# Kernel optimization log

Measured on AMD Instinct MI355X. Metric: run time of the kernel, lower is better.

Reference implementation:

```python
"""Two-layer hybrid decoder trunk with parallel head groups (Hymba-style).

Each layer is one mixer sub-layer. The normalised residual stream is adaLN-modulated by a
per-sequence conditioning vector c. A single combined input projection feeds two parallel
head groups:
  * group A: RWKV-7 time mixing (8 heads x 64) with data-dependent vector decay and a
    generalised delta-rule state update;
  * group B: forgetting attention, FoX (8 heads x 64): causal softmax attention with a
    cumulative log-forget-gate bias, evaluated over 128-query blocks.
The projection also produces a SiLU gate path of the full mixing width (Mamba-style). Branch
outputs are concatenated over head groups, multiplied by the SiLU gate, and passed through a
single output projection. The residual update is DeepNorm post-LN:
  x <- LN(alpha * x + (1 + gate_c) * sublayer(x)).

Inputs:
  x : (BATCH, SEQ, D_MODEL) float32
  c : (BATCH, D_MODEL) float32
  per-layer parameters stacked on a leading DEPTH axis.
Output:
  (BATCH, SEQ, D_MODEL)
"""
import jax, jax.numpy as jnp
from jax import lax

D_MODEL = 1024
BATCH = 2
SEQ = 16384
DEPTH = 2

HEAD_DIM = 64
RWKV_WIDTH = D_MODEL // 2
FOX_WIDTH = D_MODEL - RWKV_WIDTH
MIX_WIDTH = RWKV_WIDTH + FOX_WIDTH
RWKV_HEADS = RWKV_WIDTH // HEAD_DIM
FOX_HEADS = FOX_WIDTH // HEAD_DIM
DECAY_LORA = 64
ICLR_LORA = 64
Q_BLOCK = 128
LN_EPS = 1e-5
GN_EPS = 64e-5
DEEPNORM_ALPHA = (2 * DEPTH) ** 0.25
DEEPNORM_BETA = (8 * DEPTH) ** -0.25

RW_R0 = 0
RW_K0 = RW_R0 + RWKV_WIDTH
RW_V0 = RW_K0 + RWKV_WIDTH
RW_WD0 = RW_V0 + RWKV_WIDTH
RW_AD0 = RW_WD0 + DECAY_LORA
RW_END = RW_AD0 + ICLR_LORA
FX_Q0 = RW_END
FX_K0 = FX_Q0 + FOX_WIDTH
FX_V0 = FX_K0 + FOX_WIDTH
FX_F0 = FX_V0 + FOX_WIDTH
FX_END = FX_F0 + FOX_HEADS
GATE0 = FX_END
P_TOTAL = GATE0 + MIX_WIDTH


def _layer_norm(x, g, b, eps=LN_EPS):
    x32 = x.astype(jnp.float32)
    mu = jnp.mean(x32, axis=-1, keepdims=True)
    var = jnp.mean(jnp.square(x32 - mu), axis=-1, keepdims=True)
    return ((x32 - mu) * lax.rsqrt(var + eps)).astype(x.dtype) * g + b


def _rwkv7_scan(r, decay, k, v, kk, kka):
    """RWKV-7 recurrence. All inputs (B, T, H, N) float32.
    S_t = S_{t-1} diag(w_t) - (S_{t-1} kk_t)(kk_t*a_t)^T + v_t k_t^T ;  y_t = S_t r_t
    S: (B, H, N_v, N_k)."""
    B, T, H, N = r.shape

    def step(S, inp):
        r_t, w_t, k_t, v_t, kk_t, b_t = inp
        sa = jnp.einsum('bhvk,bhk->bhv', S, kk_t)
        S = (S * w_t[:, :, None, :]
             - sa[..., None] * b_t[:, :, None, :]
             + v_t[..., None] * k_t[:, :, None, :])
        y = jnp.einsum('bhvk,bhk->bhv', S, r_t)
        return S, y

    S0 = jnp.zeros((B, H, N, N), jnp.float32)
    xs = (jnp.moveaxis(r, 1, 0), jnp.moveaxis(decay, 1, 0), jnp.moveaxis(k, 1, 0),
          jnp.moveaxis(v, 1, 0), jnp.moveaxis(kk, 1, 0), jnp.moveaxis(kka, 1, 0))
    _, ys = lax.scan(step, S0, xs)
    return jnp.moveaxis(ys, 0, 1)


def _fox_attention(q, k, v, log_f):
    """Forgetting attention. q,k,v: (B, T, H, D); log_f: (B, T, H) float32.
    logit[t,s] = q_t.k_s/sqrt(D) + sum_{s<j<=t} log f_j, causal; swept in Q_BLOCK query blocks."""
    B, T, H, D = q.shape
    qh = q.transpose(0, 2, 1, 3)
    kh = k.transpose(0, 2, 1, 3)
    vh = v.transpose(0, 2, 1, 3)
    cum = jnp.cumsum(log_f, axis=1).transpose(0, 2, 1)
    key_pos = jnp.arange(T)
    scale = D ** -0.5

    def block(i):
        start = i * Q_BLOCK
        qb = lax.dynamic_slice_in_dim(qh, start, Q_BLOCK, axis=2)
        cb = lax.dynamic_slice_in_dim(cum, start, Q_BLOCK, axis=2)
        s = (jnp.einsum('bhqd,bhkd->bhqk', qb, kh).astype(jnp.float32) * scale
             + cb[..., None] - cum[:, :, None, :])
        q_pos = start + jnp.arange(Q_BLOCK)
        s = jnp.where(q_pos[:, None] >= key_pos[None, :], s, -jnp.inf)
        p = jax.nn.softmax(s, axis=-1)
        return jnp.einsum('bhqk,bhkd->bhqd', p.astype(vh.dtype), vh)

    out = lax.map(block, jnp.arange(T // Q_BLOCK))
    return out.transpose(1, 0, 3, 2, 4).reshape(B, T, H * D)


def _hybrid_layer(x, c, w_ada, b_ada, w_in, rwkv_mix, w0, w_up, a0, a_up, k_k, k_a, r_k,
                  gn_g, gn_b, fox_bf, w_out, ln_g, ln_b):
    B, T, _ = x.shape
    mod = c @ w_ada + b_ada
    shift, scale, gate = jnp.split(mod, 3, axis=-1)
    h = x * (1.0 + scale[:, None, :]) + shift[:, None, :]

    proj = h @ w_in

    rw = proj[..., :RW_END]
    rw_prev = jnp.pad(rw, ((0, 0), (1, 0), (0, 0)))[:, :-1]
    rw = rw + (rw_prev - rw) * rwkv_mix
    hs = (B, T, RWKV_HEADS, HEAD_DIM)
    r = rw[..., RW_R0:RW_K0].astype(jnp.float32)
    k = rw[..., RW_K0:RW_V0].astype(jnp.float32)
    v = rw[..., RW_V0:RW_WD0].astype(jnp.float32)
    w_low = rw[..., RW_WD0:RW_AD0].astype(jnp.float32)
    a_low = rw[..., RW_AD0:RW_END].astype(jnp.float32)
    w_log = -jax.nn.softplus(-(w0 + jnp.tanh(w_low) @ w_up)) - 0.5
    decay = jnp.exp(-jnp.exp(w_log))
    a = jax.nn.sigmoid(a0 + a_low @ a_up)
    kk = (k * k_k).reshape(hs)
    kk = kk / jnp.maximum(jnp.sqrt(jnp.sum(kk * kk, axis=-1, keepdims=True)), 1e-12)
    k = k * (1.0 + (a - 1.0) * k_a)
    r_h, k_h, v_h, a_h = r.reshape(hs), k.reshape(hs), v.reshape(hs), a.reshape(hs)
    y_a = _rwkv7_scan(r_h, decay.reshape(hs), k_h, v_h, kk, kk * a_h)
    mu = jnp.mean(y_a, axis=-1, keepdims=True)
    var = jnp.mean(jnp.square(y_a - mu), axis=-1, keepdims=True)
    y_a = ((y_a - mu) * lax.rsqrt(var + GN_EPS)).reshape(B, T, RWKV_WIDTH) * gn_g + gn_b
    bonus = jnp.sum(r_h * k_h * r_k.reshape(RWKV_HEADS, HEAD_DIM), axis=-1, keepdims=True) * v_h
    y_a = (y_a + bonus.reshape(B, T, RWKV_WIDTH)).astype(x.dtype)

    fs = (B, T, FOX_HEADS, HEAD_DIM)
    q_f = proj[..., FX_Q0:FX_K0].reshape(fs)
    k_f = proj[..., FX_K0:FX_V0].reshape(fs)
    v_f = proj[..., FX_V0:FX_F0].reshape(fs)
    log_f = jax.nn.log_sigmoid(proj[..., FX_F0:FX_END].astype(jnp.float32) + fox_bf)
    y_b = _fox_attention(q_f, k_f, v_f, log_f).astype(x.dtype)

    g_path = jax.nn.silu(proj[..., GATE0:P_TOTAL])
    y = jnp.concatenate([y_a, y_b], axis=-1) * g_path
    out = y @ w_out

    return _layer_norm(DEEPNORM_ALPHA * x + (1.0 + gate[:, None, :]) * out, ln_g, ln_b)


def setup_inputs(seed: int = 0) -> dict:
    key = jax.random.key(seed)
    ks = jax.random.split(key, 24)
    f32 = jnp.float32
    nrm = lambda k, shape, s: (jax.random.normal(k, shape, f32) * s)

    x = jax.random.normal(ks[0], (BATCH, SEQ, D_MODEL), f32)
    c = jax.random.normal(ks[1], (BATCH, D_MODEL), f32)
    emb_ln_g = 1.0 + nrm(ks[2], (D_MODEL,), 0.02)
    emb_ln_b = nrm(ks[3], (D_MODEL,), 0.02)

    w_ada = nrm(ks[4], (DEPTH, D_MODEL, 3 * D_MODEL), 0.1 * D_MODEL ** -0.5)
    b_ada = nrm(ks[5], (DEPTH, 3 * D_MODEL), 0.01)
    col_scale = (jnp.ones((P_TOTAL,), f32)
                 .at[RW_V0:RW_WD0].set(DEEPNORM_BETA)
                 .at[FX_V0:FX_F0].set(DEEPNORM_BETA))
    w_in = nrm(ks[6], (DEPTH, D_MODEL, P_TOTAL), D_MODEL ** -0.5) * col_scale
    rwkv_mix = jax.random.uniform(ks[7], (DEPTH, RW_END), f32)
    w0 = jax.random.uniform(ks[8], (DEPTH, RWKV_WIDTH), f32, -6.0, -1.0)
    w_up = nrm(ks[9], (DEPTH, DECAY_LORA, RWKV_WIDTH), 0.1 * DECAY_LORA ** -0.5)
    a0 = nrm(ks[10], (DEPTH, RWKV_WIDTH), 0.1)
    a_up = nrm(ks[11], (DEPTH, ICLR_LORA, RWKV_WIDTH), 0.1 * ICLR_LORA ** -0.5)
    k_k = 0.85 + nrm(ks[12], (DEPTH, RWKV_WIDTH), 0.02)
    k_a = 1.0 + nrm(ks[13], (DEPTH, RWKV_WIDTH), 0.02)
    r_k = nrm(ks[14], (DEPTH, RWKV_WIDTH), 0.1)
    gn_g = 1.0 + nrm(ks[15], (DEPTH, RWKV_WIDTH), 0.02)
    gn_b = nrm(ks[16], (DEPTH, RWKV_WIDTH), 0.02)
    fox_bf = 3.0 + nrm(ks[17], (DEPTH, FOX_HEADS), 0.5)
    w_out = nrm(ks[18], (DEPTH, MIX_WIDTH, D_MODEL), MIX_WIDTH ** -0.5) * DEEPNORM_BETA
    ln_g = 1.0 + nrm(ks[19], (DEPTH, D_MODEL), 0.02)
    ln_b = nrm(ks[20], (DEPTH, D_MODEL), 0.02)
    return {"x": x, "c": c, "emb_ln_g": emb_ln_g, "emb_ln_b": emb_ln_b,
            "w_ada": w_ada, "b_ada": b_ada, "w_in": w_in, "rwkv_mix": rwkv_mix,
            "w0": w0, "w_up": w_up, "a0": a0, "a_up": a_up, "k_k": k_k, "k_a": k_a,
            "r_k": r_k, "gn_g": gn_g, "gn_b": gn_b, "fox_bf": fox_bf, "w_out": w_out,
            "ln_g": ln_g, "ln_b": ln_b}


def reference(x, c, emb_ln_g, emb_ln_b, w_ada, b_ada, w_in, rwkv_mix, w0, w_up, a0, a_up,
              k_k, k_a, r_k, gn_g, gn_b, fox_bf, w_out, ln_g, ln_b):
    h = _layer_norm(x, emb_ln_g, emb_ln_b)
    for l in range(DEPTH):
        h = _hybrid_layer(h, c, w_ada[l], b_ada[l], w_in[l], rwkv_mix[l], w0[l], w_up[l],
                          a0[l], a_up[l], k_k[l], k_a[l], r_k[l], gn_g[l], gn_b[l],
                          fox_bf[l], w_out[l], ln_g[l], ln_b[l])
    return h
```

## Files before the change

kernel.hip:

```cpp
#include <hip/hip_runtime.h>
#include <cstdio>
#include <cstdint>
namespace pg8 {
#define PG8_LAS __attribute__((address_space(3)))
typedef unsigned short bf16_t;
typedef short bf16x8 __attribute__((ext_vector_type(8)));
typedef float f32x4 __attribute__((ext_vector_type(4)));
typedef unsigned u32x4 __attribute__((ext_vector_type(4)));
constexpr int BM = 256, BK = 64, HALF = 128, HTB = HALF * BK * 2  , STAGE_BYTES = 8 * HTB, NXCD = 8, WGM = 8;

__host__ __device__ __forceinline__ int lds_byte(int r, int c) { const int st = (r >> 4) * 2 + (c >> 5), rr = r & 15, cc = c & 31, ob = rr * 64 + cc * 2; return st * 1024 + (ob ^ (((ob >> 9) & 1) << 5)); }
__host__ __device__ __forceinline__ void stage_rc(int b, int& R, int& C) { const int st = b / 1024, sb = b % 1024, swz = sb ^ (((sb >> 9) & 1) << 5); R = (st >> 1) * 16 + swz / 64; C = (st & 1) * 32 + (swz % 64) / 2; }
__host__ __device__ __forceinline__ int perm32(int rho) { const int n = rho >> 4, i = rho & 15; return 8 * (i >> 2) + 4 * n + (i & 3); }

struct Unit { int pm, pn; };
struct Gemm { const bf16_t* A; const bf16_t* Bt; int M, N, K; };

struct StaticOrder {
    int nM, nN, nwg, G, c;
    __host__ __device__ void init(int M, int N, int G_, int c_) { nM = M / BM; nN = N / BM; nwg = nM * nN; G = G_; c = c_; }
    __host__ __device__ bool next(int i, Unit& u) const {
        const long L = (long)i * G + c; if (L >= nwg) return false;
        int wgid = (int)L; { const int q = nwg / NXCD, r = nwg % NXCD, xcd = wgid % NXCD, off = wgid / NXCD; wgid = (xcd < r ? xcd * (q + 1) : r * (q + 1) + (xcd - r) * q) + off; }
        const int nig = WGM * nN, gid = wgid / nig, fm = gid * WGM, gsz = (nM - fm) < WGM ? (nM - fm) : WGM;
// ... 39 lines not shown
                    *(u32x4*)(rowp + bj * HALF) = w; } }
    }
};

template <class Epi, class Sched, bool ALIGN_EPI = false, bool SP2 = false>
__device__ __forceinline__ void gemm_phase(PG8_LAS unsigned char* lds, const Gemm g, const Sched& S, const Epi& E) {
    int tid = threadIdx.x; asm volatile("" : "+v"(tid));
    const int wid = __builtin_amdgcn_readfirstlane(tid >> 6), lane = tid & 63, wr = wid >> 2, wc = wid & 3, fr = lane & 15, fq = lane >> 4;
    const int K = g.K, nt = K / BK;
    unsigned voffA[2], voffB[2];
#pragma unroll
    for (int i = 0; i < 2; ++i) { int R, C; stage_rc(tid * 16 + i * 8192, R, C); const int Rb = Epi::PERM ? ((R & ~31) + perm32(R & 31)) : R;
        voffA[i] = (unsigned)(R * K + C) * 2u; voffB[i] = (unsigned)(Rb * K + C) * 2u; }
    const size_t kstep = (size_t)(BK * 2);
    const size_t hstep = (size_t)HALF * K * 2;
    const size_t tstep = 2 * hstep;
    const unsigned ldsw = (unsigned)wid * 1024u;
    const int aoff = lds_byte(wr * 64 + fr, fq * 8), boff = lds_byte(wc * 32 + fr, fq * 8);
#define PG8_SA(b, h) (((b) * 2 + (h)) * HTB)
#define PG8_SB(b, h) ((4 + (b) * 2 + (h)) * HTB)
#define PG8_STAGE(bufoff, gbase, voff) do { _Pragma("unroll") for (int _i = 0; _i < 2; ++_i) \
        __builtin_amdgcn_global_load_lds((const unsigned*)((const char*)(gbase) + (voff)[_i]), (PG8_LAS unsigned*)(lds + (bufoff) + ldsw + _i * 8192), 16, 0, 0); } while (0)
#define PG8_LDA(dst, b, h) do { _Pragma("unroll") for (int m = 0; m < 4; ++m) _Pragma("unroll") for (int k = 0; k < 2; ++k) dst[m][k] = *(const PG8_LAS bf16x8*)(lds + PG8_SA(b, h) + aoff + m * 2048 + k * 1024); } while (0)
#define PG8_LDB(dst, b, h) do { _Pragma("unroll") for (int n = 0; n < 2; ++n) _Pragma("unroll") for (int k = 0; k < 2; ++k) dst[n][k] = *(const PG8_LAS bf16x8*)(lds + PG8_SB(b, h) + boff + n * 2048 + k * 1024); } while (0)
#define PG8_MMA(ai, bj, At, Bt) do { __builtin_amdgcn_s_setprio(1); _Pragma("unroll") for (int m = 0; m < 4; ++m) _Pragma("unroll") for (int n = 0; n < 2; ++n) _Pragma("unroll") for (int k = 0; k < 2; ++k) \
        acc[ai][bj][m][n] = __builtin_amdgcn_mfma_f32_16x16x32_bf16(Bt[n][k], At[m][k], acc[ai][bj][m][n], 0, 0, 0); __builtin_amdgcn_s_setprio(0); } while (0)
#define PG8_WAIT_V(n) asm volatile("s_waitcnt vmcnt(" #n ")" ::: "memory")
#define PG8_WAIT_L(n) asm volatile("s_waitcnt lgkmcnt(" #n ")" ::: "memory")
#define PG8_BAR __builtin_amdgcn_s_barrier()
#define PG8_SCHED __builtin_amdgcn_sched_barrier(0)
    Unit cur, nxt; int ui = 0;
    if (!S.next(0, cur)) return;
    f32x4 acc[2][2][4][2];
#pragma unroll
    for (int a = 0; a < 2; ++a)
#pragma unroll
        for (int b = 0; b < 2; ++b)
#pragma unroll
            for (int m = 0; m < 4; ++m)
#pragma unroll
                for (int n = 0; n < 2; ++n) acc[a][b][m][n] = (f32x4){0.f, 0.f, 0.f, 0.f};
    bf16x8 At[4][2], B0[2][2], B1[2][2];
    const char* cA = (const char*)g.A + (size_t)cur.pm * tstep; const char* cB = (const char*)g.Bt + (size_t)cur.pn * tstep;
    S.a_ready(cur);
    if constexpr (SP2) {
        PG8_STAGE(PG8_SB(0, 0), cB, voffB); PG8_STAGE(PG8_SB(0, 1), cB + hstep, voffB); PG8_STAGE(PG8_SA(0, 0), cA, voffA); PG8_STAGE(PG8_SA(0, 1), cA + hstep, voffA);
        if (wr == 1) PG8_BAR;
        PG8_WAIT_V(2); PG8_BAR;
        PG8_STAGE(PG8_SB(1, 0), cB + kstep, voffB); PG8_STAGE(PG8_SA(1, 0), cA + kstep, voffA); PG8_STAGE(PG8_SB(1, 1), cB + hstep + kstep, voffB);
        PG8_WAIT_V(6); PG8_BAR;
    } else {
        PG8_STAGE(PG8_SB(0, 0), cB, voffB); PG8_STAGE(PG8_SA(0, 0), cA, voffA); PG8_STAGE(PG8_SB(0, 1), cB + hstep, voffB); PG8_STAGE(PG8_SA(0, 1), cA + hstep, voffA);
        if (wr == 1) PG8_BAR;
        PG8_WAIT_V(4); PG8_BAR;
        PG8_STAGE(PG8_SB(1, 0), cB + kstep, voffB); PG8_STAGE(PG8_SA(1, 0), cA + kstep, voffA); PG8_STAGE(PG8_SB(1, 1), cB + hstep + kstep, voffB);
        PG8_WAIT_V(6); PG8_BAR;
    }
    for (;;) {
        const bool has_next = S.next(ui + 1, nxt);
        const char* nA = has_next ? (const char*)g.A + (size_t)nxt.pm * tstep : cA; const char* nB = has_next ? (const char*)g.Bt + (size_t)nxt.pn * tstep : cB;
        for (int t = 0; t < nt; t += 2) {
            const bool last = (t == nt - 2);
            const char* a1 = cA + (size_t)(t + 1) * kstep;
            const char* a2 = last ? nA : cA + (size_t)(t + 2) * kstep; const char* b2 = last ? nB : cB + (size_t)(t + 2) * kstep;
            const char* a3 = a2 + kstep; const char* b3 = b2 + kstep;
            if (last && has_next) S.a_ready(nxt);
            if constexpr (SP2) {
            PG8_LDB(B0, 0, 0); PG8_LDB(B1, 0, 1); PG8_SCHED; PG8_LDA(At, 0, 0); PG8_STAGE(PG8_SA(1, 1), a1 + hstep, voffA);
            PG8_WAIT_V(8); PG8_WAIT_L(0); PG8_BAR; PG8_MMA(0, 0, At, B0); PG8_MMA(0, 1, At, B1); PG8_BAR; PG8_SCHED;
            PG8_LDA(At, 0, 1); PG8_STAGE(PG8_SB(0, 0), b2, voffB); PG8_STAGE(PG8_SB(0, 1), b2 + hstep, voffB); PG8_STAGE(PG8_SA(0, 0), a2, voffA);
            PG8_WAIT_V(8); PG8_WAIT_L(0); PG8_BAR; PG8_MMA(1, 0, At, B0); PG8_MMA(1, 1, At, B1); PG8_BAR; PG8_SCHED;
            PG8_LDB(B0, 1, 0); PG8_LDB(B1, 1, 1); PG8_SCHED; PG8_LDA(At, 1, 0); PG8_STAGE(PG8_SA(0, 1), a2 + hstep, voffA);
            PG8_WAIT_V(8); PG8_WAIT_L(0); PG8_BAR; PG8_MMA(0, 0, At, B0); PG8_MMA(0, 1, At, B1); PG8_BAR; PG8_SCHED;
            PG8_LDA(At, 1, 1); PG8_STAGE(PG8_SB(1, 0), b3, voffB); PG8_STAGE(PG8_SB(1, 1), b3 + hstep, voffB); PG8_STAGE(PG8_SA(1, 0), a3, voffA);
            PG8_WAIT_V(8); PG8_WAIT_L(0); PG8_BAR; PG8_MMA(1, 0, At, B0); PG8_MMA(1, 1, At, B1); PG8_BAR; PG8_SCHED;
            } else {
            PG8_LDB(B0, 0, 0); PG8_SCHED; PG8_LDA(At, 0, 0); PG8_STAGE(PG8_SA(1, 1), a1 + hstep, voffA);
            PG8_WAIT_L(8); PG8_BAR; PG8_WAIT_L(0); PG8_MMA(0, 0, At, B0); PG8_BAR; PG8_SCHED;
            PG8_LDB(B1, 0, 1); PG8_STAGE(PG8_SB(0, 0), b2, voffB);
            PG8_BAR; PG8_WAIT_L(0); PG8_MMA(0, 1, At, B1); PG8_BAR;
            PG8_LDA(At, 0, 1); PG8_STAGE(PG8_SA(0, 0), a2, voffA);
            PG8_BAR; PG8_WAIT_L(0); PG8_MMA(1, 0, At, B0); PG8_BAR; PG8_SCHED;
            PG8_STAGE(PG8_SB(0, 1), b2 + hstep, voffB);
            PG8_WAIT_V(6); PG8_BAR; PG8_MMA(1, 1, At, B1); PG8_BAR;
            PG8_LDB(B0, 1, 0); PG8_SCHED; PG8_LDA(At, 1, 0); PG8_STAGE(PG8_SA(0, 1), a2 + hstep, voffA);
            PG8_WAIT_L(8); PG8_BAR; PG8_WAIT_L(0); PG8_MMA(0, 0, At, B0); PG8_BAR; PG8_SCHED;
            PG8_LDB(B1, 1, 1); PG8_STAGE(PG8_SB(1, 0), b3, voffB);
            PG8_BAR; PG8_WAIT_L(0); PG8_MMA(0, 1, At, B1); PG8_BAR;
            PG8_LDA(At, 1, 1); PG8_STAGE(PG8_SA(1, 0), a3, voffA);
            PG8_BAR; PG8_WAIT_L(0); PG8_MMA(1, 0, At, B0); PG8_BAR; PG8_SCHED;
            PG8_STAGE(PG8_SB(1, 1), b3 + hstep, voffB);
            PG8_WAIT_V(6); PG8_BAR; PG8_MMA(1, 1, At, B1); PG8_BAR;
            }
        }
        if constexpr (ALIGN_EPI) { if (wr == 0) PG8_BAR; }
        if constexpr (!Epi::AFTER_DRAIN) { E(acc, cur, wr, wc, fr, fq); S.done(cur); }
        if (!has_next) break;
#pragma unroll
        for (int a = 0; a < 2; ++a)
#pragma unroll
            for (int b = 0; b < 2; ++b)
#pragma unroll
                for (int m = 0; m < 4; ++m)
#pragma unroll
                    for (int n = 0; n < 2; ++n) acc[a][b][m][n] = (f32x4){0.f, 0.f, 0.f, 0.f};
        cur = nxt; cA = nA; cB = nB; ++ui;
        if constexpr (ALIGN_EPI) { if (wr == 1) PG8_BAR; }
    }
    PG8_WAIT_V(0);
    if constexpr (!ALIGN_EPI) { if (wr == 0) PG8_BAR; }
    PG8_BAR;
    if constexpr (Epi::AFTER_DRAIN) { E.fused(acc, cur, wr, wc, fr, fq, lds, wid, lane); S.done(cur); }
#undef PG8_SA
#undef PG8_SB
#undef PG8_STAGE
#undef PG8_LDA
#undef PG8_LDB
#undef PG8_MMA
#undef PG8_WAIT_V
#undef PG8_WAIT_L
#undef PG8_BAR
#undef PG8_SCHED
}
}
#include <hip/hip_cooperative_groups.h>
namespace cg = cooperative_groups;
#define LAS __attribute__((address_space(3)))
typedef unsigned short bf16;
typedef float f32x4 __attribute__((ext_vector_type(4)));
typedef float f32x2 __attribute__((ext_vector_type(2)));
typedef float f32x16 __attribute__((ext_vector_type(16)));
typedef short bf16x8 __attribute__((ext_vector_type(8)));
typedef short s16x4 __attribute__((ext_vector_type(4)));
typedef unsigned u32x4 __attribute__((ext_vector_type(4)));
typedef unsigned u32x2 __attribute__((ext_vector_type(2)));
typedef __bf16 bf16x2_t __attribute__((ext_vector_type(2)));

constexpr int BATCH = 2, T = 16384, D = 1024, M = BATCH * T, DEPTH = 2;
constexpr int NPROJ = 4352, NSRC = 4232;
constexpr int LDA = 1280, LDV = 512, LDB = 2560;
constexpr float LN_EPS = 1e-5f, GN_EPS = 64e-5f;
constexpr float DN_ALPHA = 1.41421356237f;
constexpr float C2 = 0.125f * 1.4426950408889634f;
constexpr float L2E = 1.4426950408889634f;
constexpr size_t MiB = 1u << 20;
constexpr size_t WS_CTL = 0, CTL_ZERO_BYTES = 1 * MiB;
constexpr size_t WS_WIN = 2 * MiB, WS_WOUT = 20 * MiB, WS_CUM = 24 * MiB, WS_SCS = 25 * MiB, WS_SCN = 30 * MiB;
constexpr size_t WS_XN = WS_SCN;
constexpr size_t WS_CSUM = 29 * MiB + 512 * 1024;
constexpr size_t WS_LORA = 29 * MiB;
constexpr size_t WS_PA = 190 * MiB, WS_YA = WS_PA, WS_YM = WS_PA  , WS_PV = 270 * MiB, WS_PB = 302 * MiB, WS_VS = 462 * MiB, WS_FS = 494 * MiB, WS_SI = 502 * MiB, WS_END = 506 * MiB;
constexpr int CW_QUEUE = 64;
constexpr int CW_KMAX = 1024;
constexpr int CW_MOD = 16384;
constexpr int LDS_BYTES = 147456;
#ifndef PROBE_REP
#define PROBE_REP 0
#endif

__device__ __forceinline__ unsigned f2bf(float f) { unsigned u = __builtin_bit_cast(unsigned, f); return (u + 0x7fffu + ((u >> 16) & 1u)) >> 16; }
__device__ __forceinline__ unsigned pk2(float lo, float hi) { return f2bf(lo) | (f2bf(hi) << 16); }
__device__ __forceinline__ float bf2f(unsigned short v) { return __uint_as_float(((unsigned)v) << 16); }
__device__ __forceinline__ float bflo(unsigned w) { return __uint_as_float(w << 16); }
__device__ __forceinline__ float bfhi(unsigned w) { return __uint_as_float(w & 0xffff0000u); }
__device__ __forceinline__ unsigned cvtpk(float lo, float hi) { f32x2 v = {lo, hi}; bf16x2_t b = __builtin_convertvector(v, bf16x2_t); return __builtin_bit_cast(unsigned, b); }
__device__ __forceinline__ float row16_sum(float x) {
    x += __uint_as_float(__builtin_amdgcn_update_dpp(0, __float_as_uint(x), 0xB1, 0xF, 0xF, true));
    x += __uint_as_float(__builtin_amdgcn_update_dpp(0, __float_as_uint(x), 0x4E, 0xF, 0xF, true));
    x += __uint_as_float(__builtin_amdgcn_update_dpp(0, __float_as_uint(x), 0x141, 0xF, 0xF, true));
    x += __uint_as_float(__builtin_amdgcn_update_dpp(0, __float_as_uint(x), 0x140, 0xF, 0xF, true));
    return x;
}
__device__ __forceinline__ float wave_sum(float v) { v = row16_sum(v); v += __shfl_xor(v, 16); v += __shfl_xor(v, 32); return v; }
__device__ __forceinline__ float fast_sigmoid(float x) { return 1.f / (1.f + __expf(-x)); }

struct Args { const float* in[21]; float* out; unsigned char* ws; };

struct EpiProj {
    static constexpr bool PERM = true, AFTER_DRAIN = false;
    bf16 *PA, *PVb, *PB;
    __device__ __forceinline__ void operator()(const pg8::f32x4 (&acc)[2][2][4][2], const pg8::Unit& u, int wr, int wc, int fr, int fq) const {
        const int row0 = u.pm * 256 + wr * 64 + fr; const int pn = u.pn;
        bf16* base; int ldc, colt; float sc = 1.f; bool act = false;
        if (pn < 4) { base = PA; ldc = LDA; colt = pn * 256; }
        else if (pn < 6) { base = PVb; ldc = LDV; colt = (pn - 4) * 256; }
        else if (pn == 6) { base = PA; ldc = LDA; colt = 1024; }
        else { base = PB; ldc = LDB; colt = (pn - 7) * 256; if (pn < 9) sc = C2; if (pn >= 13) act = true; }
        const int col0 = colt + wc * 32 + 8 * fq;
#pragma unroll
        for (int ai = 0; ai < 2; ++ai)
#pragma unroll
            for (int m = 0; m < 4; ++m) { bf16* rowp = base + (size_t)(row0 + ai * 128 + m * 16) * ldc + col0;
#pragma unroll
                for (int bj = 0; bj < 2; ++bj) { pg8::f32x4 v0 = acc[ai][bj][m][0], v1 = acc[ai][bj][m][1];
                    if (act) {
#pragma unroll
                        for (int e = 0; e < 4; ++e) { v0[e] = v0[e] * fast_sigmoid(v0[e]); v1[e] = v1[e] * fast_sigmoid(v1[e]); } }
                    v0 = v0 * sc; v1 = v1 * sc; u32x4 w; w.x = cvtpk(v0[0], v0[1]); w.y = cvtpk(v0[2], v0[3]); w.z = cvtpk(v1[0], v1[1]); w.w = cvtpk(v1[2], v1[3]);
                    *(u32x4*)(rowp + bj * 128) = w; } }
    }
};
struct EpiOut {
    static constexpr bool PERM = false, AFTER_DRAIN = false;
    float* hz; const float* modl;
    __device__ __forceinline__ void operator()(const pg8::f32x4 (&acc)[2][2][4][2], const pg8::Unit& u, int wr, int wc, int fr, int fq) const {
        const int col0 = u.pn * 256 + wc * 32 + 4 * fq; const int b = (u.pm * 256) >= T ? 1 : 0; const float* gate = modl + b * 3072 + 2048;
#pragma unroll
        for (int bj = 0; bj < 2; ++bj)
#pragma unroll
            for (int n = 0; n < 2; ++n) { const int c = col0 + bj * 128 + n * 16; const f32x4 g = *(const f32x4*)(gate + c) + 1.0f;
#pragma unroll
                for (int ai = 0; ai < 2; ++ai)
#pragma unroll
                    for (int m = 0; m < 4; ++m) { const int r = u.pm * 256 + ai * 128 + wr * 64 + m * 16 + fr; float* p = hz + (size_t)r * D + c;
                        const f32x4 hx = *(const f32x4*)p; f32x4 a; a[0] = acc[ai][bj][m][n][0]; a[1] = acc[ai][bj][m][n][1]; a[2] = acc[ai][bj][m][n][2]; a[3] = acc[ai][bj][m][n][3];
                        *(f32x4*)p = hx * DN_ALPHA + g * a; } }
    }
};

__device__ __forceinline__ int win_map(int n) { if (n < 1664) return n; if (n < 1672) return 3200 + n - 1664; if (n < 1792) return -1; if (n < 3328) return n - 128; return n - 120; }
template <bool MAP> __device__ __forceinline__ void transpose_item(const float* W, int Nsrc, int Ndst, bf16* WT, LAS float* scr, int item, int lane) {
    const int nblk = Ndst / 32, kb = item / nblk, nb = item % nblk, k0 = 64 * kb, n0 = 32 * nb;
    const int src = MAP ? win_map(n0 + (lane & 31)) : n0 + (lane & 31);
#pragma unroll 8
    for (int i = 0; i < 32; ++i) { const int kk = 2 * i + (lane >> 5); scr[kk * 33 + (lane & 31)] = src >= 0 ? W[(size_t)(k0 + kk) * Nsrc + src] : 0.f; }
    asm volatile("s_waitcnt lgkmcnt(0)" ::: "memory");
    const int c = lane & 7;
#pragma unroll
    for (int j = 0; j < 4; ++j) { const int n = (lane >> 3) + 8 * j; const LAS float* s = scr + (8 * c) * 33 + n;
        u32x4 o; o.x = pk2(s[0 * 33], s[1 * 33]); o.y = pk2(s[2 * 33], s[3 * 33]); o.z = pk2(s[4 * 33], s[5 * 33]); o.w = pk2(s[6 * 33], s[7 * 33]);
        *(u32x4*)(WT + (size_t)(n0 + n) * 1024 + k0 + 8 * c) = o; }
    asm volatile("s_waitcnt lgkmcnt(0)" ::: "memory");
}
__device__ __forceinline__ void p0a(const Args& a, LAS unsigned char* lds, int tid, int lane, int wave, int G) {
    LAS float* scr = (LAS float*)(lds + wave * 16384);
    const int gw = blockIdx.x * 8 + wave, NGW = G * 8;
    constexpr int I_IN = 16 * (NPROJ / 32), I_OUT = 16 * 32;
    for (int it = gw; it < 2 * (I_IN + I_OUT); it += NGW) {
        int r = it; const int l = r / (I_IN + I_OUT); r -= l * (I_IN + I_OUT);
        if (r < I_IN) transpose_item<true>(a.in[6] + (size_t)l * 1024 * NSRC, NSRC, NPROJ, (bf16*)(a.ws + WS_WIN) + (size_t)l * NPROJ * 1024, scr, r, lane);
        else transpose_item<false>(a.in[18] + (size_t)l * 1024 * 1024, 1024, 1024, (bf16*)(a.ws + WS_WOUT) + (size_t)l * 1024 * 1024, scr, r - I_IN, lane);
    }
    { bf16* LT = (bf16*)(a.ws + WS_LORA);
      for (int w = blockIdx.x * 512 + tid; w < 2 * 2 * 512 * 64; w += G * 512) { const int k = w & 63, n = (w >> 6) & 511, which = (w >> 15) & 1, l = w >> 16;
          const float* src = (which ? a.in[11] : a.in[9]) + (size_t)l * 64 * 512; LT[w] = (bf16)f2bf(src[k * 512 + n]); } }
    float* mod = (float*)(a.ws + WS_CTL) + CW_MOD;
    const float* cvec = a.in[1];
    for (int w = blockIdx.x * 512 + tid; w < 2 * 16 * 3072; w += G * 512) {
        const int j = w % 3072, sl = (w / 3072) % 16, l = w / (3072 * 16);
        const float* wa = a.in[4] + (size_t)l * 1024 * 3072 + (size_t)(sl * 64) * 3072 + j;
        float s0 = 0.f, s1 = 0.f;
#pragma unroll 8
        for (int i = 0; i < 64; ++i) { const float wv = wa[(size_t)i * 3072]; s0 += cvec[sl * 64 + i] * wv; s1 += cvec[1024 + sl * 64 + i] * wv; }
        if (sl == 0) { const float bb = a.in[5][l * 3072 + j]; s0 += bb; s1 += bb; }
        atomicAdd(mod + (l * 2 + 0) * 3072 + j, s0); atomicAdd(mod + (l * 2 + 1) * 3072 + j, s1);
    }
}
__device__ __forceinline__ void ln_rows(const float* src, const float* g, const float* bb, float* dst, bf16* xn, const float* modn, int lane, int wave, int G) {
    const int gw = blockIdx.x * 8 + wave, NGW = G * 8;
    f32x4 gv[4], bv[4];
#pragma unroll
    for (int j = 0; j < 4; ++j) { gv[j] = ((const f32x4*)g)[lane + 64 * j]; bv[j] = ((const f32x4*)bb)[lane + 64 * j]; }
    for (int m0 = gw * 2; m0 < M; m0 += NGW * 2) {
        f32x4 v[2][4]; float s[2], s2[2];
#pragma unroll
        for (int u = 0; u < 2; ++u) { const f32x4* xr = (const f32x4*)(src + (size_t)(m0 + u) * D) + lane; s[u] = 0.f;
#pragma unroll
            for (int j = 0; j < 4; ++j) { v[u][j] = xr[64 * j]; s[u] += (v[u][j].x + v[u][j].y) + (v[u][j].z + v[u][j].w); } }
#pragma unroll
        for (int u = 0; u < 2; ++u) s[u] = row16_sum(s[u]);
#pragma unroll
        for (int o = 16; o < 64; o <<= 1) {
#pragma unroll
            for (int u = 0; u < 2; ++u) s[u] += __shfl_xor(s[u], o); }
#pragma unroll
        for (int u = 0; u < 2; ++u) { const float mean = s[u] * (1.f / D); s2[u] = 0.f;
#pragma unroll
            for (int j = 0; j < 4; ++j) { v[u][j] = v[u][j] - mean; s2[u] += (v[u][j].x * v[u][j].x + v[u][j].y * v[u][j].y) + (v[u][j].z * v[u][j].z + v[u][j].w * v[u][j].w); } }
#pragma unroll
        for (int u = 0; u < 2; ++u) s2[u] = row16_sum(s2[u]);
#pragma unroll
        for (int o = 16; o < 64; o <<= 1) {
#pragma unroll
            for (int u = 0; u < 2; ++u) s2[u] += __shfl_xor(s2[u], o); }
#pragma unroll
        for (int u = 0; u < 2; ++u) { const int m = m0 + u;
            const float rstd = 1.f / sqrtf(s2[u] * (1.f / D) + LN_EPS);
            f32x4* o = (f32x4*)(dst + (size_t)m * D) + lane;
            const int b = m >= T ? 1 : 0;
#pragma unroll
            for (int j = 0; j < 4; ++j) { const f32x4 hv = v[u][j] * rstd * gv[j] + bv[j]; o[64 * j] = hv;
                if (modn) { const f32x4 sh = ((const f32x4*)(modn + b * 3072))[lane + 64 * j], sc = ((const f32x4*)(modn + b * 3072 + 1024))[lane + 64 * j];
                    const f32x4 y = hv * (sc + 1.0f) + sh; u32x2 w; w.x = pk2(y.x, y.y); w.y = pk2(y.z, y.w);
                    *((u32x2*)(xn + (size_t)m * D) + lane + 64 * j) = w; } } }
    }
}
__device__ __forceinline__ int crow(int r, int hi) { return (r & 3) + 8 * (r >> 2) + 4 * hi; }
__device__ __forceinline__ float tanh_fast(float x) { const float e = __expf(2.f * x); return 1.f - 2.f / (e + 1.f); }
__device__ __forceinline__ void cum_kmax(const Args& a, LAS unsigned char* lds, int l, int bh, int tid, int lane, int wave) {
    const int b = bh >> 3, h = bh & 7;
    const bf16* PA = (const bf16*)(a.ws + WS_PA); const bf16* PB = (const bf16*)(a.ws + WS_PB);
    float* cum = (float*)(a.ws + WS_CUM) + (size_t)bh * T;
    const float bf = a.in[17][l * 8 + h];
    LAS float* red = (LAS float*)lds;
    const int t0 = tid * 32;
    float s = 0.f, kmx = 0.f;
// ... 356 lines not shown
          for (int o = 1; o < 64; o <<= 1) { const float up = __shfl_up(inc, o); if (lane >= o) inc += up; }
          float ex = inc - tot;
          offL[4 * lane] = ex; ex += v4[0]; offL[4 * lane + 1] = ex; ex += v4[1]; offL[4 * lane + 2] = ex; ex += v4[2]; offL[4 * lane + 3] = ex; }
      __syncthreads(); }
    const float ref = cumh[q0 + 255] + offL[(q0 + 255) >> 6];
    const int srow = tid >> 3, sch = tid & 7;
    const bf16* Kg = PB + rowbase * LDB + 512 + h * 64 + sch * 8; const bf16* Vg = Kg + 512;
    LAS unsigned char* Ks = lds + AT_KS; LAS unsigned char* Vs = lds + AT_VS; LAS float* biasL = (LAS float*)(lds + AT_BIAS);
    LAS float* wsf = (LAS float*)(lds + AT_WSF) + wid * 32; volatile LAS unsigned* flag = (volatile LAS unsigned*)(lds + AT_FLAG);
    if (tid < 3) flag[tid] = 0u;
    float m = -INFINITY, lsum = 0.f; f32x16 o0 = {}, o1 = {};
    u32x4 kreg, vreg; float breg = 0.f, bnx = 0.f;
    int j = qb * 4 + 3;
    { kreg = *(const u32x4*)(Kg + (size_t)(64 * j + srow) * LDB); vreg = *(const u32x4*)(Vg + (size_t)(64 * j + srow) * LDB);
      if (tid < 64) breg = (ref - (cumh[64 * j + tid] + offL[j])) * L2E; bnx = j > 0 ? (ref - (cumh[64 * j - 1] + offL[j - 1])) * L2E : 0.f; }
    const int q4 = (lane & 15) >> 2, p4 = lane & 3, blk = (lane >> 4) & 1;
    const int qrow = q0 + wid * 32 + r32;
    int it = 0;
    __syncthreads();
    for (;;) {
        *(LAS u32x4*)(Ks + srow * 144 + sch * 16) = kreg; *(LAS u32x4*)(Vs + srow * 144 + sch * 16) = vreg; if (tid < 64) biasL[tid] = breg;
        const float bnx_cur = bnx;
        __syncthreads();
        if (j > 0) { const int jn = j - 1;
            kreg = *(const u32x4*)(Kg + (size_t)(64 * jn + srow) * LDB); vreg = *(const u32x4*)(Vg + (size_t)(64 * jn + srow) * LDB);
            if (tid < 64) breg = (ref - (cumh[64 * jn + tid] + offL[jn])) * L2E; bnx = jn > 0 ? (ref - (cumh[64 * jn - 1] + offL[jn - 1])) * L2E : 0.f; }
        if (64 * j <= q0 + 32 * wid + 31) {
            f32x16 p0 = {}, p1 = {};
#pragma unroll
            for (int d0 = 0; d0 < 4; ++d0) {
                const bf16x8 k0 = *(const LAS bf16x8*)(Ks + r32 * 144 + d0 * 32 + hi * 16);
                const bf16x8 k1 = *(const LAS bf16x8*)(Ks + (32 + r32) * 144 + d0 * 32 + hi * 16);
                p0 = __builtin_amdgcn_mfma_f32_32x32x16_bf16(k0, qr[d0], p0, 0, 0, 0);
                p1 = __builtin_amdgcn_mfma_f32_32x32x16_bf16(k1, qr[d0], p1, 0, 0, 0); }
#pragma unroll
            for (int g = 0; g < 4; ++g) { const f32x4 b0 = *(const LAS f32x4*)(biasL + 8 * g + 4 * hi), b1 = *(const LAS f32x4*)(biasL + 32 + 8 * g + 4 * hi);
#pragma unroll
                for (int e = 0; e < 4; ++e) { p0[4 * g + e] += b0[e]; p1[4 * g + e] += b1[e]; } }
            if (64 * j + 63 > q0 + 32 * wid) {
#pragma unroll
                for (int r = 0; r < 16; ++r) { const int kv = 64 * j + crow(r, hi); if (kv > qrow) p0[r] = -INFINITY; if (kv + 32 > qrow) p1[r] = -INFINITY; } }
            float mx = fmaxf(p0[0], p1[0]);
#pragma unroll
            for (int r = 1; r < 16; ++r) mx = fmaxf(mx, fmaxf(p0[r], p1[r]));
            mx = fmaxf(mx, __shfl_xor(mx, 32));
            const float mnew = fmaxf(m, mx); const float f = __builtin_amdgcn_exp2f(m - mnew); m = mnew;
            float rs = 0.f;
#pragma unroll
            for (int r = 0; r < 16; ++r) { p0[r] = __builtin_amdgcn_exp2f(p0[r] - mnew); p1[r] = __builtin_amdgcn_exp2f(p1[r] - mnew); rs += p0[r] + p1[r]; }
            lsum = lsum * f + rs;
            if (__any(f != 1.f)) {
                if (hi == 0) wsf[r32] = f;
                asm volatile("s_waitcnt lgkmcnt(0)" ::: "memory");
#pragma unroll
                for (int r = 0; r < 16; ++r) { const float fr = wsf[crow(r, hi)]; o0[r] *= fr; o1[r] *= fr; }
            }
            u32x4 pw[4];
            pw[0] = (u32x4){cvtpk(p0[0], p0[1]), cvtpk(p0[2], p0[3]), cvtpk(p0[4], p0[5]), cvtpk(p0[6], p0[7])};
            pw[1] = (u32x4){cvtpk(p0[8], p0[9]), cvtpk(p0[10], p0[11]), cvtpk(p0[12], p0[13]), cvtpk(p0[14], p0[15])};
            pw[2] = (u32x4){cvtpk(p1[0], p1[1]), cvtpk(p1[2], p1[3]), cvtpk(p1[4], p1[5]), cvtpk(p1[6], p1[7])};
            pw[3] = (u32x4){cvtpk(p1[8], p1[9]), cvtpk(p1[10], p1[11]), cvtpk(p1[12], p1[13]), cvtpk(p1[14], p1[15])};
#pragma unroll
            for (int s = 0; s < 4; ++s) { const int kvb = 16 * (s & 1) + 32 * (s >> 1);
                const LAS unsigned char* va = Vs + (kvb + 4 * hi + q4) * 144 + (16 * blk + 4 * p4) * 2;
                const s16x4 l0 = vtr(va), h0 = vtr(va + 8 * 144), l1 = vtr(va + 64), h1 = vtr(va + 8 * 144 + 64);
                const bf16x8 vf0 = {l0[0], l0[1], l0[2], l0[3], h0[0], h0[1], h0[2], h0[3]}, vf1 = {l1[0], l1[1], l1[2], l1[3], h1[0], h1[1], h1[2], h1[3]};
                const bf16x8 pa = __builtin_bit_cast(bf16x8, pw[s]);
                o0 = __builtin_amdgcn_mfma_f32_32x32x16_bf16(pa, vf0, o0, 0, 0, 0);
                o1 = __builtin_amdgcn_mfma_f32_32x32x16_bf16(pa, vf1, o1, 0, 0, 0); }
        }
        if (j == 0) break;
        const bool need = (qbound + bnx_cur > m - 40.f);
        if (tid == 0) flag[(it + 1) % 3] = 0u;
        if (__any(need) && lane == 0) flag[it % 3] = 1u;
        __syncthreads();
        const unsigned cont = flag[it % 3];
        if (!cont) break;
        --j; ++it;
    }
    lsum += __shfl_xor(lsum, 32);
    if (hi == 0) wsf[r32] = 1.f / lsum;
    asm volatile("s_waitcnt lgkmcnt(0)" ::: "memory");
    bf16* Ow = (bf16*)(a.ws + WS_YM) + (rowbase + q0 + wid * 32) * D + 512 + h * 64 + r32;
    const bf16* Gw = PB + (rowbase + q0 + wid * 32) * LDB + 2048 + h * 64 + r32;
#pragma unroll
    for (int r = 0; r < 16; ++r) { const float inv = wsf[crow(r, hi)]; bf16* op = Ow + (size_t)crow(r, hi) * D; const bf16* gp = Gw + (size_t)crow(r, hi) * LDB;
        op[0] = (bf16)f2bf(o0[r] * inv * bf2f(gp[0])); op[32] = (bf16)f2bf(o1[r] * inv * bf2f(gp[32])); }
    __syncthreads();
}
__device__ __forceinline__ void p3a_phase(const Args& a, LAS unsigned char* lds, int l, int tid, int lane, int wave) {
    unsigned* ctr = (unsigned*)(a.ws + WS_CTL) + CW_QUEUE + 64 * l;
    volatile LAS unsigned* task = (volatile LAS unsigned*)(lds + AT_TASK);
    for (;;) {
        __syncthreads();
        if (tid == 0) task[0] = atomicAdd(ctr, 1u);
        __syncthreads();
        const unsigned tk = task[0];
        if (tk >= 240u + 1024u) break;
        int t2 = tid; asm volatile("" : "+v"(t2)); const int lane2 = t2 & 63;
        if (tk < 240u) { scan_task<false>(a, lds, (int)(tk / 15u), (int)(tk % 15u), t2, lane2, wave, (unsigned*)(a.ws + WS_CTL) + CW_QUEUE + 2048 + 64 * l + (tk / 15u), l); }
        else { const unsigned u = tk - 240u; attn_unit(a, lds, l, (int)(u & 15), 63 - (int)(u >> 4), t2, lane2, wave); }
    }
}
__device__ __forceinline__ void p3b_phase(const Args& a, LAS unsigned char* lds, int l, int tid, int lane, int wave) {
    unsigned* ctr = (unsigned*)(a.ws + WS_CTL) + CW_QUEUE + 512 + 64 * l;
    volatile LAS unsigned* task = (volatile LAS unsigned*)(lds + AT_TASK);
    for (;;) {
        __syncthreads();
        if (tid == 0) task[0] = atomicAdd(ctr, 1u);
        __syncthreads();
        const unsigned tk = task[0];
        if (tk >= 256u) break;
        scan_task<true>(a, lds, (int)(tk >> 4), (int)(tk & 15), tid, lane, wave, nullptr, l);
    }
}

__device__ __forceinline__ float red16m(float x) {
    x += __uint_as_float(__builtin_amdgcn_update_dpp(0, __float_as_uint(x), 0xB1, 0xF, 0xF, true));
    x += __uint_as_float(__builtin_amdgcn_update_dpp(0, __float_as_uint(x), 0x4E, 0xF, 0xF, true));
    x += __uint_as_float(__builtin_amdgcn_update_dpp(0, __float_as_uint(x), 0x141, 0xF, 0xF, true));
    x += __uint_as_float(__builtin_amdgcn_update_dpp(0, __float_as_uint(x), 0x140, 0xF, 0xF, true));
    return x;
}
__device__ __forceinline__ void merge_phase(const Args& a, int l, int tid, int lane, int wave, int G) {
    const float* YA = (const float*)(a.ws + WS_YA); const bf16* VS = (const bf16*)(a.ws + WS_VS); const bf16* PB = (const bf16*)(a.ws + WS_PB);
    const bf16* PVo = (const bf16*)(a.ws + WS_PV);
    const float* SCS = (const float*)(a.ws + WS_SCS); bf16* YM = (bf16*)(a.ws + WS_YM);
    const int hd = 4 * (wave & 1) + (lane >> 4), c0 = hd * 64 + 4 * (lane & 15), tsub = wave >> 1;
    const f32x4 gg = *(const f32x4*)(a.in[15] + l * 512 + c0), gb = *(const f32x4*)(a.in[16] + l * 512 + c0);
    constexpr int MT = 4;
    for (int mb = blockIdx.x * (4 * MT); mb < M; mb += G * (4 * MT)) {
        f32x4 ya[MT]; u32x2 vv[MT], g1[MT], g2[MT], yb[MT]; float rkr[MT], mean[MT], var[MT];
#pragma unroll
        for (int u = 0; u < MT; ++u) { const int m = mb + 4 * u + tsub; const int b = m >= T ? 1 : 0, t = m - b * T;
            ya[u] = *(const f32x4*)(YA + (size_t)m * 512 + c0); vv[u] = *(const u32x2*)(VS + (size_t)m * 512 + c0);
            g1[u] = *(const u32x2*)(PB + (size_t)m * LDB + 1536 + c0); g2[u] = *(const u32x2*)(PB + (size_t)m * LDB + 2048 + c0);
            yb[u] = *(const u32x2*)(PVo + (size_t)m * LDV + c0);
            rkr[u] = SCS[((size_t)(b * 8 + hd) * T + t) * 4 + 2]; }
#pragma unroll
        for (int u = 0; u < MT; ++u) mean[u] = red16m((ya[u][0] + ya[u][1]) + (ya[u][2] + ya[u][3])) * (1.f / 64.f);
#pragma unroll
        for (int u = 0; u < MT; ++u) { const f32x4 d = ya[u] - mean[u]; var[u] = red16m((d[0] * d[0] + d[1] * d[1]) + (d[2] * d[2] + d[3] * d[3])) * (1.f / 64.f); }
#pragma unroll
        for (int u = 0; u < MT; ++u) { const int m = mb + 4 * u + tsub; const float rs = rsqrtf(var[u] + GN_EPS);
            f32x4 v4 = {bflo(vv[u].x), bfhi(vv[u].x), bflo(vv[u].y), bfhi(vv[u].y)};
            f32x4 ga = {bflo(g1[u].x), bfhi(g1[u].x), bflo(g1[u].y), bfhi(g1[u].y)}, gbv = {bflo(g2[u].x), bfhi(g2[u].x), bflo(g2[u].y), bfhi(g2[u].y)};
            f32x4 y2 = {bflo(yb[u].x), bfhi(yb[u].x), bflo(yb[u].y), bfhi(yb[u].y)};
            const f32x4 yn = ((ya[u] - mean[u]) * rs * gg + gb + v4 * rkr[u]) * ga; const f32x4 yo = y2 * gbv;
            u32x2 o1 = {pk2(yn[0], yn[1]), pk2(yn[2], yn[3])}, o2 = {pk2(yo[0], yo[1]), pk2(yo[2], yo[3])};
            *(u32x2*)(YM + (size_t)m * D + c0) = o1; *(u32x2*)(YM + (size_t)m * D + 512 + c0) = o2; }
    }
}

#ifndef N_LAUNCH_MODE
#define N_LAUNCH_MODE 1
#endif
template <int MASK, bool COOP> __device__ __forceinline__ void run_phases(const Args& a, LAS unsigned char* lds, int l0, int l1) {
    const int G = gridDim.x;
#define LAUNDER() int tid = threadIdx.x; asm volatile("" : "+v"(tid)); const int lane = tid & 63, wave = __builtin_amdgcn_readfirstlane(tid >> 6); (void)lane; (void)wave
    float* hbuf = a.out;
    const float* mod = (const float*)(a.ws + WS_CTL) + CW_MOD;
    bf16* XN = (bf16*)(a.ws + WS_XN);
#define GSYNC() do { if constexpr (COOP) cg::this_grid().sync(); } while (0)
    if constexpr (MASK & 1) { LAUNDER(); p0a(a, lds, tid, lane, wave, G); GSYNC(); }
    if constexpr (MASK & 2) { LAUNDER(); ln_rows(a.in[0], a.in[2], a.in[3], hbuf, XN, mod, lane, wave, G); GSYNC(); }
#pragma unroll 1
    for (int l = l0; l < l1; ++l) {
        for (int rep = 0; rep < ((PROBE_REP & 4) ? 2 : 1); ++rep)
        if constexpr (MASK & 4) { pg8::Gemm g{XN, (const bf16*)(a.ws + WS_WIN) + (size_t)l * NPROJ * 1024, M, NPROJ, 1024}; pg8::StaticOrder S; S.init(M, NPROJ, G, (int)blockIdx.x);
          EpiProj E{(bf16*)(a.ws + WS_PA), (bf16*)(a.ws + WS_PV), (bf16*)(a.ws + WS_PB)};
          pg8::gemm_phase<EpiProj, pg8::StaticOrder, true, true>(lds, g, S, E); GSYNC(); }
        for (int rep = 0; rep < ((PROBE_REP & 8) ? 2 : 1); ++rep)
        if constexpr (MASK & 8) { LAUNDER(); prep_phase(a, lds, l, tid, lane, wave, G); GSYNC(); }
        if constexpr (MASK & 16) { { LAUNDER(); p3a_phase(a, lds, l, tid, lane, wave); } GSYNC(); { LAUNDER(); p3b_phase(a, lds, l, tid, lane, wave); } GSYNC(); }
        if constexpr (MASK & 64) { pg8::Gemm g{(const bf16*)(a.ws + WS_YM), (const bf16*)(a.ws + WS_WOUT) + (size_t)l * 1024 * 1024, M, D, D}; pg8::StaticOrder S; S.init(M, D, G, (int)blockIdx.x);
          EpiOut E{hbuf, mod + l * 2 * 3072};
          pg8::gemm_phase<EpiOut, pg8::StaticOrder, true, true>(lds, g, S, E); GSYNC(); }
        if constexpr (MASK & 128) { LAUNDER(); ln_rows(hbuf, a.in[19] + l * D, a.in[20] + l * D, hbuf, XN, (l + 1 < DEPTH) ? mod + (l + 1) * 2 * 3072 : nullptr, lane, wave, G);
          if (l + 1 < l1) GSYNC(); }
    }
#undef GSYNC
#undef LAUNDER
}
#ifndef FMASK
#define FMASK 0xFF
#endif
#if N_LAUNCH_MODE == 1
__global__ void __launch_bounds__(512, 2) hymba_fwd(Args a) {
    extern __shared__ __attribute__((aligned(16))) unsigned char lds_raw[];
    run_phases<FMASK, true>(a, (LAS unsigned char*)lds_raw, 0, DEPTH);
}
#else
template <int MASK> __global__ void __launch_bounds__(512, 2) hymba_phase(Args a, int l) {
    extern __shared__ __attribute__((aligned(16))) unsigned char lds_raw[];
    run_phases<MASK, false>(a, (LAS unsigned char*)lds_raw, l, l + 1);
}
template <int MASK> static void launch_phase(const Args& a, int l, hipStream_t stream) {
    static bool attr = false;
    if (!attr) { (void)hipFuncSetAttribute((const void*)hymba_phase<MASK>, hipFuncAttributeMaxDynamicSharedMemorySize, LDS_BYTES); attr = true; }
    hipLaunchKernelGGL(hymba_phase<MASK>, dim3(256), dim3(512), LDS_BYTES, stream, a, l);
}
#endif

extern "C" void kernel_launch(void* const* d_in, const int* in_sizes, int n_in, void* d_out, int out_size, void* d_ws, size_t ws_size, hipStream_t stream) {
    if (n_in != 21 || ws_size < WS_END) { fprintf(stderr, "kernel_launch: unexpected n_in %d / ws %zu\n", n_in, ws_size); return; }
    (void)hipMemsetAsync((char*)d_ws + WS_CTL, 0, CTL_ZERO_BYTES, stream);
    Args a{};
    for (int i = 0; i < 21; ++i) a.in[i] = (const float*)d_in[i];
    a.out = (float*)d_out; a.ws = (unsigned char*)d_ws;
#if N_LAUNCH_MODE == 1
    static int grid = 0;
    if (grid == 0) {
        int dev = 0, cus = 0, per_cu = 0;
        (void)hipGetDevice(&dev); (void)hipDeviceGetAttribute(&cus, hipDeviceAttributeMultiprocessorCount, dev);
        (void)hipFuncSetAttribute((const void*)hymba_fwd, hipFuncAttributeMaxDynamicSharedMemorySize, LDS_BYTES);
        (void)hipOccupancyMaxActiveBlocksPerMultiprocessor(&per_cu, (const void*)hymba_fwd, 512, LDS_BYTES);
        if (per_cu < 1) per_cu = 1;
        (void)hipGetLastError();
        grid = cus * per_cu;
    }
    void* args[] = {&a};
    hipError_t e = hipLaunchCooperativeKernel((const void*)hymba_fwd, dim3(grid), dim3(512), args, LDS_BYTES, stream);
    if (e != hipSuccess) fprintf(stderr, "cooperative launch failed: %s (grid %d)\n", hipGetErrorString(e), grid);
#else
    launch_phase<1>(a, 0, stream); launch_phase<2>(a, 0, stream);
    for (int l = 0; l < DEPTH; ++l) { launch_phase<4>(a, l, stream); launch_phase<8>(a, l, stream); launch_phase<16>(a, l, stream); launch_phase<32>(a, l, stream); launch_phase<64>(a, l, stream); launch_phase<128>(a, l, stream); }
#endif
}
```

Baseline: 3.124 ms.

## Replace cooperative grid sync with hierarchical per-XCD atomic barrier

Replaces cg::this_grid().sync() after the first phase with a custom two-level barrier. Blocks first arrive on a per-XCD counter, then one leader per XCD arrives on a top-level counter, with spin-waits on generation words. The goal is to cut grid-wide barrier latency and cross-die atomic traffic between the many phases of the persistent kernel. It brings risks of memory-ordering bugs, reliance on zeroed control-buffer state, and a timeout fallback that could silently break correctness.

Result: faster. 2.877 ms (-7.9%).

```diff
diff --git a/kernel.hip b/kernel.hip
--- a/kernel.hip
+++ b/kernel.hip
@@ -215,6 +215,7 @@
 constexpr size_t WS_PA = 190 * MiB, WS_YA = WS_PA, WS_YM = WS_PA  , WS_PV = 270 * MiB, WS_PB = 302 * MiB, WS_VS = 462 * MiB, WS_FS = 494 * MiB, WS_SI = 502 * MiB, WS_END = 506 * MiB;
 constexpr int CW_QUEUE = 64;
 constexpr int CW_KMAX = 1024;
+constexpr int CW_BAR = 4096;
 constexpr int CW_MOD = 16384;
 constexpr int LDS_BYTES = 147456;
 #ifndef PROBE_REP
@@ -877,6 +878,74 @@
     }
 }
 
+#define XB_TMO      128
+#define XB_XCNT(j)  (256  + 64 * (j))
+#define XB_XSUB(j)  (1280 + 64 * (j))
+#define XB_XGEN(j)  (2304 + 64 * (j))
+#define XB_TOP      3328
+#define XB_TOPGEN   3392
+#define XCD_BAR_WORDS 3456
+#define XB_SPIN_CAP (1u << 18)
+
+__device__ __forceinline__ unsigned xb_ld(unsigned* p)              { return __hip_atomic_load(p, __ATOMIC_RELAXED, __HIP_MEMORY_SCOPE_AGENT); }
+__device__ __forceinline__ unsigned xb_add(unsigned* p, unsigned v) { return __hip_atomic_fetch_add(p, v, __ATOMIC_RELAXED, __HIP_MEMORY_SCOPE_AGENT); }
+__device__ __forceinline__ unsigned xb_xcc_id() { return (unsigned)__builtin_amdgcn_s_getreg((3 << 11) | 20) & 0xFu; }
+#define XB_SPIN(cond, bar) do { unsigned _sp = 0; while (cond) { __builtin_amdgcn_s_sleep(1); \
+    if ((++_sp & 255u) == 0u) { if (xb_ld(&(bar)[XB_TMO])) break; if (_sp > XB_SPIN_CAP) { atomicAdd(&(bar)[XB_TMO], 1u); break; } } } } while (0)
+
+struct XcdBarrier {
+    unsigned* bar; unsigned x;
+    volatile LAS unsigned* st;
+};
+
+__device__ __forceinline__ XcdBarrier xcd_barrier_post(unsigned* bar, volatile LAS unsigned* st) {
+    XcdBarrier b; b.bar = bar; b.x = xb_xcc_id(); b.st = st;
+    if (threadIdx.x == 0) (void)xb_add(&bar[XB_XCNT(b.x)], 1u);
+    return b;
+}
+__device__ __forceinline__ void xcd_barrier_complete(unsigned* bar, unsigned x, unsigned& nloc, unsigned& nx) {
+    const unsigned G = gridDim.x * gridDim.y * gridDim.z;
+    unsigned sum, cnt, mine, sp = 0u;
+    for (;;) {
+        sum = 0u; cnt = 0u; mine = 0u;
+#pragma unroll
+        for (unsigned j = 0; j < 16; ++j) { const unsigned c = xb_ld(&bar[XB_XCNT(j)]); sum += c; cnt += (c > 0u) ? 1u : 0u; mine = (j == x) ? c : mine; }
+        if (sum == G) break;
+        __builtin_amdgcn_s_sleep(1);
+        if ((++sp & 255u) == 0u) { if (xb_ld(&bar[XB_TMO])) break; if (sp > XB_SPIN_CAP) { atomicAdd(&bar[XB_TMO], 1u); break; } }
+    }
+    nloc = mine > 0u ? mine : 1u; nx = cnt > 0u ? cnt : 1u;
+}
+
+__device__ __forceinline__ void xcd_barrier(const XcdBarrier& b) {
+    asm volatile("s_waitcnt vmcnt(0)" ::: "memory");
+    __syncthreads();
+    if (threadIdx.x == 0) {
+        unsigned* bar = b.bar;
+        __builtin_amdgcn_s_waitcnt(0);
+        unsigned nloc = b.st[0], nx = b.st[1];
+        if (nloc == 0u) { xcd_barrier_complete(bar, b.x, nloc, nx); b.st[0] = nloc; b.st[1] = nx; }
+        const unsigned old = xb_add(&bar[XB_XSUB(b.x)], 1u);
+        const unsigned gen = old / nloc;
+        if (old + 1u == (gen + 1u) * nloc) {
+            __builtin_amdgcn_fence(__ATOMIC_RELEASE, "agent");
+            asm volatile("s_waitcnt vmcnt(0)" ::: "memory");
+            const unsigned og = xb_add(&bar[XB_TOP], 1u);
+            const unsigned tg = og / nx;
+            if (og + 1u == (tg + 1u) * nx) xb_add(&bar[XB_TOPGEN], 1u);
+            else XB_SPIN(xb_ld(&bar[XB_TOPGEN]) == tg, bar);
+            __builtin_amdgcn_fence(__ATOMIC_ACQUIRE, "agent");
+            xb_add(&bar[XB_XGEN(b.x)], 1u);
+            asm volatile("s_waitcnt vmcnt(0)" ::: "memory");
+        } else {
+            XB_SPIN(xb_ld(&bar[XB_XGEN(b.x)]) == gen, bar);
+            __builtin_amdgcn_fence(__ATOMIC_ACQUIRE, "agent");
+            asm volatile("s_waitcnt vmcnt(0)" ::: "memory");
+        }
+    }
+    __syncthreads();
+}
+
 #ifndef N_LAUNCH_MODE
 #define N_LAUNCH_MODE 1
 #endif
@@ -886,7 +955,15 @@
     float* hbuf = a.out;
     const float* mod = (const float*)(a.ws + WS_CTL) + CW_MOD;
     bf16* XN = (bf16*)(a.ws + WS_XN);
-#define GSYNC() do { if constexpr (COOP) cg::this_grid().sync(); } while (0)
+    XcdBarrier xbar; xbar.bar = nullptr; xbar.x = 0; xbar.st = nullptr;
+    if constexpr (COOP) {
+        volatile LAS unsigned* st = (volatile LAS unsigned*)(lds + 140128);
+        if (threadIdx.x < 2) st[threadIdx.x] = 0u;
+        __syncthreads();
+        xbar = xcd_barrier_post((unsigned*)(a.ws + WS_CTL) + CW_BAR, st);
+    }
+    int nsync = 0;
+#define GSYNC() do { if constexpr (COOP) { if (nsync++ == 0) cg::this_grid().sync(); else xcd_barrier(xbar); } } while (0)
     if constexpr (MASK & 1) { LAUNDER(); p0a(a, lds, tid, lane, wave, G); GSYNC(); }
     if constexpr (MASK & 2) { LAUNDER(); ln_rows(a.in[0], a.in[2], a.in[3], hbuf, XN, mod, lane, wave, G); GSYNC(); }
 #pragma unroll 1
```
